# Performance work log

Hardware: AMD Instinct MI355X
Metric: run time of the kernel (lower is better)

## Reference

```python
import math
import jax, jax.numpy as jnp
from jax import lax

D_MODEL = 2048
BATCH = 4
SEQ = 2048
DEPTH = 4

GRID_W = 64
CTX_LEN = 256
HEAD_DIM = 64
D_MIX = D_MODEL
N_GROUPS = 4
GROUP_W = D_MIX // N_GROUPS
LRU_HEADS = GROUP_W // HEAD_DIM
LRU_BLOCK = GROUP_W // LRU_HEADS
LRU_CONV = 4
LRU_C = 8.0
MLA_HEADS = 8
MLA_NOPE = 64
MLA_ROPE = 32
MLA_V = GROUP_W // MLA_HEADS
MLA_Q_RANK = 384
MLA_KV_RANK = 256
DIFF_HEADS = 4
DIFF_D = 64
DIFF_V = GROUP_W // DIFF_HEADS
GQA_Q_HEADS = GROUP_W // HEAD_DIM
GQA_KV_HEADS = 2
GQA_GROUP = GQA_Q_HEADS // GQA_KV_HEADS
WINDOW = 128
D_FF = 5632
MACARON_WEIGHT = 0.5
ROPE_BASE = 10000.0
Q_BLOCK = 128
RMS_EPS = 1e-6
NEG_INF = -1e30
N_MOD = 9

COLS_LRU = 2 * GROUP_W
COLS_MLA = MLA_Q_RANK + MLA_KV_RANK + MLA_ROPE
COLS_DIFF = 2 * DIFF_HEADS * 2 * DIFF_D + DIFF_HEADS * DIFF_V
COLS_GQA = (GQA_Q_HEADS + 2 * GQA_KV_HEADS) * HEAD_DIM
N_IN = COLS_LRU + COLS_MLA + COLS_DIFF + COLS_GQA
IN_SPLITS = (COLS_LRU, COLS_LRU + COLS_MLA, COLS_LRU + COLS_MLA + COLS_DIFF)


F32 = jnp.float32


def rmsnorm(x, g):
    xf = x.astype(F32)
    y = xf * lax.rsqrt(jnp.mean(xf * xf, axis=-1, keepdims=True) + RMS_EPS)
    return (y * g.astype(F32)).astype(x.dtype)


def axial_rope_tables(rows, rot_dim):
    row = jnp.repeat(jnp.arange(rows, dtype=F32), GRID_W)
    col = jnp.tile(jnp.arange(GRID_W, dtype=F32), rows)
    per_axis = rot_dim // 2
    inv = ROPE_BASE ** (-jnp.arange(0, per_axis, 2, dtype=F32) / per_axis)
    ang = jnp.concatenate([row[:, None] * inv, col[:, None] * inv], axis=-1)
    return jnp.cos(ang), jnp.sin(ang)


def apply_rope(x, cos, sin):
    half = x.shape[-1] // 2
    xf = x.astype(F32)
    x1, x2 = xf[..., :half], xf[..., half:]
    c = cos[None, :, None, :]
    s = sin[None, :, None, :]
    return jnp.concatenate([x1 * c - x2 * s, x1 * s + x2 * c], axis=-1).astype(x.dtype)


def modulation(cvec, w_mod, b_mod):
    m = jax.nn.silu(cvec) @ w_mod + b_mod
    return jnp.split(m, N_MOD, axis=-1)


def sublayer_in(x, g_pre, shift, scale):
    return rmsnorm(x, g_pre) * (1 + scale) + shift


def sublayer_out(x, y, g_post, gate, weight):
    return x + weight * gate * rmsnorm(y, g_post)


def swiglu(h, w_in, w_out):
    g, u = jnp.split(h @ w_in, 2, axis=-1)
    return (jax.nn.silu(g) * u) @ w_out


def ffn_sublayer(x, mods, g_pre, g_post, w_in, w_out):
    shift, scale, gate = mods
    h = sublayer_in(x, g_pre, shift, scale)
    return sublayer_out(x, swiglu(h, w_in, w_out), g_post, gate, MACARON_WEIGHT)


def merge_heads(y):
    return y.reshape(y.shape[:2] + (GROUP_W,))


def blockwise(fn, q):
    bsz, n = q.shape[:2]
    nb = n // Q_BLOCK
    qb = jnp.moveaxis(q.reshape((bsz, nb, Q_BLOCK) + q.shape[2:]), 1, 0)
    out = jnp.moveaxis(lax.map(fn, qb), 0, 1)
    return out.reshape((bsz, n) + out.shape[3:])


def softmax_attend(q, k, v, scale):
    s = jnp.einsum('bqhd,bkhd->bhqk', q, k).astype(F32) * scale
    p = jax.nn.softmax(s, axis=-1).astype(v.dtype)
    return jnp.einsum('bhqk,bkhe->bqhe', p, v)


def diff_attend(q, k, v, lam, scale):
    s = jnp.einsum('bqhjd,bkhjd->bhjqk', q, k).astype(F32) * scale
    p = jax.nn.softmax(s, axis=-1)
    w = (p[:, :, 0] - lam * p[:, :, 1]).astype(v.dtype)
    return jnp.einsum('bhqk,bkhe->bqhe', w, v)


def sink_softmax(s, sink):
    col = jnp.broadcast_to(sink, s.shape[:-1] + (1,))
    return jax.nn.softmax(jnp.concatenate([col, s], axis=-1), axis=-1)[..., 1:]


def depthwise_conv_centred(u, w, b):
    y = lax.conv_general_dilated(
        u, w[:, None, :].astype(u.dtype), window_strides=(1,),
        padding=[(LRU_CONV // 2, LRU_CONV - 1 - LRU_CONV // 2)],
        dimension_numbers=('NWC', 'WIO', 'NWC'), feature_group_count=u.shape[-1])
    return y + b.astype(u.dtype)


def rglru_coeffs(u, w_g, b_g, lam):
    bsz, n, ch = u.shape
    ub = u.reshape(bsz, n, LRU_HEADS, LRU_BLOCK)
    g = jnp.einsum('bnhi,ghij->gbnhj', ub, w_g.astype(F32)).reshape(2, bsz, n, ch)
    g = g + b_g.astype(F32)[:, None, None, :]
    r = jax.nn.sigmoid(g[0])
    i = jax.nn.sigmoid(g[1])
    log_a = -LRU_C * r * jax.nn.softplus(-lam.astype(F32))
    a = jnp.exp(log_a)
    return a, jnp.sqrt(-jnp.expm1(2.0 * log_a)) * (i * u)


def linear_scan(a, b, reverse):
    def combine(p, q):
        return p[0] * q[0], q[0] * p[1] + q[1]
    return lax.associative_scan(combine, (a, b), reverse=reverse, axis=1)[1]


def rglru_mixer(cols_lat, cols_ctx, conv_w, conv_b, w_gates, b_gates, lam, ctx_out):
    xb_l, gate_l = jnp.split(cols_lat, 2, axis=-1)
    xb_c, gate_c = jnp.split(cols_ctx, 2, axis=-1)
    u_l = depthwise_conv_centred(xb_l, conv_w, conv_b).astype(F32)
    u_c = depthwise_conv_centred(xb_c, conv_w, conv_b).astype(F32)
    h_lat, h_ctx = [], []
    for d, rev in enumerate((False, True)):
        a_c, b_c = rglru_coeffs(u_c, w_gates[d], b_gates[d], lam[d])
        hc = linear_scan(a_c, b_c, rev)
        h0 = hc[:, 0] if rev else hc[:, -1]
        a_l, b_l = rglru_coeffs(u_l, w_gates[d], b_gates[d], lam[d])
        first = -1 if rev else 0
        b_l = b_l.at[:, first].add(a_l[:, first] * h0)
        h_lat.append(linear_scan(a_l, b_l, rev))
        h_ctx.append(hc)
    y_lat = ((h_lat[0] + h_lat[1]) * jax.nn.gelu(gate_l.astype(F32))).astype(cols_lat.dtype)
    y_ctx = None
    if ctx_out:
        y_ctx = ((h_ctx[0] + h_ctx[1]) * jax.nn.gelu(gate_c.astype(F32))).astype(cols_ctx.dtype)
    return y_lat, y_ctx


def mla_queries(cols, q_norm, w_qb, rope):
    bsz, n, _ = cols.shape
    q = (rmsnorm(cols[..., :MLA_Q_RANK], q_norm) @ w_qb).reshape(bsz, n, MLA_HEADS, MLA_NOPE + MLA_ROPE)
    if rope is None:
        return q
    return jnp.concatenate([q[..., :MLA_NOPE], apply_rope(q[..., MLA_NOPE:], *rope)], axis=-1)


def mla_keys_values(cols, kv_norm, w_kvb, rope):
    bsz, n, _ = cols.shape
    ckv = cols[..., MLA_Q_RANK:MLA_Q_RANK + MLA_KV_RANK]
    k_rope = cols[..., MLA_Q_RANK + MLA_KV_RANK:][:, :, None, :]
    if rope is not None:
        k_rope = apply_rope(k_rope, *rope)
    kv = (rmsnorm(ckv, kv_norm) @ w_kvb).reshape(bsz, n, MLA_HEADS, MLA_NOPE + MLA_V)
    k = jnp.concatenate([kv[..., :MLA_NOPE],
                         jnp.broadcast_to(k_rope, (bsz, n, MLA_HEADS, MLA_ROPE))], axis=-1)
    return k, kv[..., MLA_NOPE:]


def mla_mixer(cols_lat, cols_ctx, q_norm, w_qb, kv_norm, w_kvb, rope, ctx_out):
    scale = (MLA_NOPE + MLA_ROPE) ** -0.5
    k_c, v_c = mla_keys_values(cols_ctx, kv_norm, w_kvb, None)
    k_l, v_l = mla_keys_values(cols_lat, kv_norm, w_kvb, rope)
    k_all = jnp.concatenate([k_c, k_l], axis=1)
    v_all = jnp.concatenate([v_c, v_l], axis=1)
    q_l = mla_queries(cols_lat, q_norm, w_qb, rope)
    y_lat = merge_heads(blockwise(lambda qi: softmax_attend(qi, k_all, v_all, scale), q_l))
    y_ctx = None
    if ctx_out:
        q_c = mla_queries(cols_ctx, q_norm, w_qb, None)
        y_ctx = merge_heads(softmax_attend(q_c, k_c, v_c, scale))
    return y_lat, y_ctx


def diff_project(cols, rope):
    bsz, n, _ = cols.shape
    qk = DIFF_HEADS * 2 * DIFF_D
    q = cols[..., :qk].reshape(bsz, n, 2 * DIFF_HEADS, DIFF_D)
    k = cols[..., qk:2 * qk].reshape(bsz, n, 2 * DIFF_HEADS, DIFF_D)
    v = cols[..., 2 * qk:].reshape(bsz, n, DIFF_HEADS, DIFF_V)
    if rope is not None:
        q = apply_rope(q, *rope)
        k = apply_rope(k, *rope)
    shape5 = (bsz, n, DIFF_HEADS, 2, DIFF_D)
    return q.reshape(shape5), k.reshape(shape5), v


def diff_mixer(cols_lat, cols_ctx, lam_vecs, norm_g, lam_init, rope, ctx_out):
    lv = lam_vecs.astype(F32)
    lam = jnp.exp(jnp.sum(lv[0] * lv[1])) - jnp.exp(jnp.sum(lv[2] * lv[3])) + lam_init
    scale = DIFF_D ** -0.5
    q_l, k_l, v_l = diff_project(cols_lat, rope)
    q_c, k_c, v_c = diff_project(cols_ctx, None)
    k_all = jnp.concatenate([k_c, k_l], axis=1)
    v_all = jnp.concatenate([v_c, v_l], axis=1)

    def finish(o):
        return merge_heads(rmsnorm(o, norm_g) * (1.0 - lam_init))

    y_lat = finish(blockwise(lambda qi: diff_attend(qi, k_all, v_all, lam, scale), q_l))
    y_ctx = finish(diff_attend(q_c, k_c, v_c, lam, scale)) if ctx_out else None
    return y_lat, y_ctx


def gqa_project(cols, rope):
    bsz, n, _ = cols.shape
    nq = GQA_Q_HEADS * HEAD_DIM
    nk = GQA_KV_HEADS * HEAD_DIM
    q = cols[..., :nq].reshape(bsz, n, GQA_Q_HEADS, HEAD_DIM)
    k = cols[..., nq:nq + nk].reshape(bsz, n, GQA_KV_HEADS, HEAD_DIM)
    v = cols[..., nq + nk:].reshape(bsz, n, GQA_KV_HEADS, HEAD_DIM)
    if rope is not None:
        q = apply_rope(q, *rope)
        k = apply_rope(k, *rope)
    return q.reshape(bsz, n, GQA_KV_HEADS, GQA_GROUP, HEAD_DIM), k, v


def gqa_window_attend(q, k, v, kc, vc, sink, scale):
    bsz, n, hk, grp, d = q.shape
    nb = n // WINDOW
    qb = q.reshape(bsz, nb, WINDOW, hk, grp, d)

    def band(t):
        tp = jnp.pad(t, ((0, 0), (WINDOW, WINDOW), (0, 0), (0, 0)))
        tp = tp.reshape(bsz, nb + 2, WINDOW, hk, t.shape[-1])
        return jnp.concatenate([tp[:, :-2], tp[:, 1:-1], tp[:, 2:]], axis=2)

    kb, vb = band(k), band(v)
# ... rest of the reference not shown
```

## Files before the change

### kernel.hip

```cpp
#include <hip/hip_runtime.h>
#include <cstdio>
#include <cstdint>
__device__ __forceinline__ int opq_s(int x) { asm volatile("" : "+s"(x)); return x; }
__device__ __forceinline__ unsigned char* opq_p(unsigned char* x) { asm volatile("" : "+s"(x)); return x; }
__device__ __forceinline__ int tid_opaque() { int t = (int)threadIdx.x; asm volatile("" : "+v"(t)); return t; }
namespace pg8 {
#define PG8_LAS __attribute__((address_space(3)))
typedef unsigned short bf16_t;
typedef short bf16x8 __attribute__((ext_vector_type(8)));
typedef float f32x4 __attribute__((ext_vector_type(4)));
typedef unsigned u32x4 __attribute__((ext_vector_type(4)));
constexpr int BM = 256, BK = 64, HALF = 128, HTB = HALF * BK * 2  , STAGE_BYTES = 8 * HTB, NXCD = 8, WGM = 8;

__host__ __device__ __forceinline__ int lds_byte(int r, int c) { const int st = (r >> 4) * 2 + (c >> 5), rr = r & 15, cc = c & 31, ob = rr * 64 + cc * 2; return st * 1024 + (ob ^ (((ob >> 9) & 1) << 5)); }
__host__ __device__ __forceinline__ void stage_rc(int b, int& R, int& C) { const int st = b / 1024, sb = b % 1024, swz = sb ^ (((sb >> 9) & 1) << 5); R = (st >> 1) * 16 + swz / 64; C = (st & 1) * 32 + (swz % 64) / 2; }
__host__ __device__ __forceinline__ int perm32(int rho) { const int n = rho >> 4, i = rho & 15; return 8 * (i >> 2) + 4 * n + (i & 3); }

struct Unit { int pm, pn; };
struct Gemm { const bf16_t* A; const bf16_t* Bt; int M, N, K, ld; };

struct StaticOrder {
    int nM, nN, nwg, G, c;
    __host__ __device__ void init(int M, int N, int G_, int c_) { nM = M / BM; nN = N / BM; nwg = nM * nN; G = G_; c = c_; }
    __host__ __device__ bool next(int i, Unit& u) const {
// ... 136 lines not shown
typedef unsigned v4u __attribute__((ext_vector_type(4)));
typedef unsigned v2u __attribute__((ext_vector_type(2)));
typedef float f32x4 __attribute__((ext_vector_type(4)));
typedef float f32x2 __attribute__((ext_vector_type(2)));

constexpr int D = 2048, NB = 4, SEQ = 2048, CTX = 256, PB = 2304, M = NB * PB, DEPTH = 4, DFF = 5632, NIN = 4000, NINP = 4096, NMODC = 9 * D;
constexpr int NT = 512, NW = 8;
constexpr int C_XB = 0, C_GATE = 512, C_MQ = 1024, C_MKV = 1408, C_MKR = 1664, C_DQ = 1696, C_DK = 2208, C_DV = 2720, C_GQ = 3232, C_GK = 3744, C_GV = 3872;

constexpr size_t MiB = 1u << 20;
constexpr size_t WS_CTL = 0;
constexpr size_t WS_MOD = 1 * MiB;
constexpr size_t WS_ROPE = 3 * MiB;
constexpr size_t WS_WFFI = 4 * MiB;
constexpr size_t WS_WFFO = WS_WFFI + 352 * MiB;
constexpr size_t WS_WIN = WS_WFFO + 176 * MiB;
constexpr size_t WS_WOUT = WS_WIN + 64 * MiB;
constexpr size_t WS_WQB = WS_WOUT + 32 * MiB;
constexpr size_t WS_WKVB = WS_WQB + 3 * MiB;
constexpr size_t WS_WG = WS_WKVB + 2 * MiB;
constexpr size_t WS_X = WS_WG + 8 * MiB;
constexpr size_t WS_H = WS_X + 72 * MiB;
constexpr size_t WS_ACT = WS_H + 36 * MiB;
constexpr size_t WS_Y = WS_ACT + 99 * MiB;
constexpr size_t WS_COLS = WS_Y + 72 * MiB;
constexpr size_t WS_U = WS_COLS + 72 * MiB;
constexpr size_t WS_GATES = WS_U + 9 * MiB;
constexpr size_t WS_QN = WS_GATES + 72 * MiB;
constexpr size_t WS_KVN = WS_QN + 7 * MiB;
constexpr size_t WS_QUP = WS_KVN + 5 * MiB;
constexpr size_t WS_KVUP = WS_QUP + 14 * MiB;
constexpr size_t WS_QM = WS_KVUP + 18 * MiB;
constexpr size_t WS_KM = WS_QM + 14 * MiB;
constexpr size_t WS_AB = WS_KM + 14 * MiB;
constexpr size_t WS_HS = WS_AB + 72 * MiB;
constexpr size_t WS_DIFFO = WS_HS + 36 * MiB;
constexpr size_t WS_YMIX = WS_DIFFO + 36 * MiB;
constexpr size_t WS_VTD = WS_YMIX + 36 * MiB;
constexpr size_t WS_VTG = WS_VTD + 9 * MiB;
constexpr size_t WS_VTM = WS_VTG + 3 * MiB;
constexpr size_t WS_SUM = WS_VTM + 9 * MiB;
constexpr size_t WS_YP = WS_SUM + 2 * MiB;
constexpr size_t WS_END = WS_YP + 64 * MiB;

constexpr int LDS_BYTES = 147456;

struct P { const float* in[23]; float* out; unsigned char* ws; };
typedef const __attribute__((address_space(4))) P* KP;
__device__ __forceinline__ P load_P(KP kp) {
#if defined(__HIP_DEVICE_COMPILE__)
    asm volatile("" : "+s"(kp)); P r; for (int i = 0; i < 23; ++i) r.in[i] = kp->in[i]; r.out = kp->out; r.ws = kp->ws; return r;
#else
    (void)kp; return P{};
#endif
}

#define LDS_WAIT() asm volatile("s_waitcnt lgkmcnt(0)" ::: "memory")
__device__ __forceinline__ unsigned f2bf(float f) { unsigned u = __builtin_bit_cast(unsigned, f); return (u + 0x7fffu + ((u >> 16) & 1u)) >> 16; }
__device__ __forceinline__ unsigned pk2(float lo, float hi) { return f2bf(lo) | (f2bf(hi) << 16); }
__device__ __forceinline__ float bf2f(unsigned v) { return __builtin_bit_cast(float, v << 16); }
__device__ __forceinline__ float bflo(unsigned w) { return __builtin_bit_cast(float, w << 16); }
__device__ __forceinline__ float bfhi(unsigned w) { return __builtin_bit_cast(float, w & 0xffff0000u); }
template <int XM> __device__ __forceinline__ float swz_xor(float v) { return __builtin_bit_cast(float, __builtin_amdgcn_ds_swizzle(__builtin_bit_cast(int, v), (XM << 10) | 0x1f)); }
__device__ __forceinline__ void pl32swap(unsigned& a, unsigned& b) { asm volatile("s_nop 1\n\tv_permlane32_swap_b32 %0, %1\n\ts_nop 1" : "+v"(a), "+v"(b)); }
__device__ __forceinline__ float xhalf_sum(float v) { unsigned a = __builtin_bit_cast(unsigned, v), b = a; pl32swap(a, b); return __builtin_bit_cast(float, a) + __builtin_bit_cast(float, b); }
__device__ __forceinline__ float xhalf_max(float v) { unsigned a = __builtin_bit_cast(unsigned, v), b = a; pl32swap(a, b); return fmaxf(__builtin_bit_cast(float, a), __builtin_bit_cast(float, b)); }
// ... 262 lines not shown
        pg8::gemm_phase<EpiF32, OneUnit, true, true>(lds, g, S, E);
        __syncthreads();
    }
}
__device__ __forceinline__ void phase_ffn_in(const P& p, LAS unsigned char* lds, int layer, int which) {
    unsigned char* wsb = opq_p(p.ws);
    layer = opq_s(layer);
    const bool lat = (layer == DEPTH - 1) && which == 1;
    EpiSwiglu E{(bf16*)(wsb + WS_ACT), DFF};
    run_gemm(lds, (const bf16*)(wsb + WS_H), (const bf16*)(wsb + WS_WFFI) + (size_t)(layer * 2 + which) * (2 * DFF) * D, lat ? 32 : 36, 2 * DFF, D, lat, 0, E);
}
__device__ __forceinline__ void phase_ffn_out(const P& p, LAS unsigned char* lds, int layer, int which) {
    unsigned char* wsb = opq_p(p.ws);
    layer = opq_s(layer);
    const bool lat = (layer == DEPTH - 1) && which == 1;
    const bf16* A = (const bf16*)(wsb + WS_ACT); const bf16* Bt = (const bf16*)(wsb + WS_WFFO) + (size_t)(layer * 2 + which) * D * DFF;
    if (lat) { EpiF32 E{(float*)(wsb + WS_Y), D}; run_gemm(lds, A, Bt, 32, D, DFF, 1, 0, E); }
    else run_gemm_n2048_split(lds, A, Bt, DFF, (float*)(wsb + WS_Y), (float*)(wsb + WS_YP));
}
__device__ __forceinline__ void phase_inproj(const P& p, LAS unsigned char* lds, int layer) {
    unsigned char* wsb = opq_p(p.ws);
    layer = opq_s(layer);
    EpiB16 E{(bf16*)(wsb + WS_COLS), NINP};
    run_gemm(lds, (const bf16*)(wsb + WS_H), (const bf16*)(wsb + WS_WIN) + (size_t)layer * NINP * D, 36, NINP, D, 0, 0, E);
}
__device__ __forceinline__ void phase_outproj(const P& p, LAS unsigned char* lds, int layer) {
    unsigned char* wsb = opq_p(p.ws);
    layer = opq_s(layer);
    const bool lat = (layer == DEPTH - 1);
    const bf16* A = (const bf16*)(wsb + WS_YMIX); const bf16* Bt = (const bf16*)(wsb + WS_WOUT) + (size_t)layer * D * D;
    if (lat) { EpiF32 E{(float*)(wsb + WS_Y), D}; run_gemm(lds, A, Bt, 32, D, D, 1, 0, E); }
    else run_gemm_n2048_split(lds, A, Bt, D, (float*)(wsb + WS_Y), (float*)(wsb + WS_YP));
}
__device__ __forceinline__ void phase_mgemm(const P& p, LAS unsigned char* lds, int layer) {
    unsigned char* wsb = opq_p(p.ws);
    layer = opq_s(layer);
    { EpiB16 E{(bf16*)(wsb + WS_QUP), 768};
      run_gemm(lds, (const bf16*)(wsb + WS_QN), (const bf16*)(wsb + WS_WQB) + (size_t)layer * 768 * 384, 36, 768, 384, 0, 0, E); }
    __syncthreads();
    { EpiB16 E{(bf16*)(wsb + WS_KVUP), 1024};
      run_gemm(lds, (const bf16*)(wsb + WS_KVN), (const bf16*)(wsb + WS_WKVB) + (size_t)layer * 1024 * 256, 36, 1024, 256, 0, 148, E); }
    __syncthreads();
    { EpiF32 E{(float*)(wsb + WS_GATES), 2048};
      run_gemm(lds, (const bf16*)(wsb + WS_U), (const bf16*)(wsb + WS_WG) + (size_t)layer * 2048 * 512, 36, 2048, 512, 0, 0, E); }
}


__device__ __forceinline__ void transpose_tok_item(const bf16* src, int ss, bf16* dst, LAS unsigned short* scr, int lane) {
#pragma unroll
    for (int i = 0; i < 8; ++i) { const int id = lane + 64 * i, row = id >> 3, ch = id & 7;
        const v4u w = *(const v4u*)(src + (size_t)row * ss + ch * 8);
        LAS unsigned* d = (LAS unsigned*)(scr + row * 66 + ch * 8);
        d[0] = w.x; d[1] = w.y; d[2] = w.z; d[3] = w.w; }
    LDS_WAIT(); asm volatile("" ::: "memory");
#pragma unroll
    for (int i = 0; i < 8; ++i) { const int id = lane + 64 * i, e = id >> 3, ch = id & 7;
        unsigned v[8];
#pragma unroll
        for (int k = 0; k < 8; ++k) v[k] = scr[(ch * 8 + k) * 66 + e];
        v4u w; w.x = v[0] | (v[1] << 16); w.y = v[2] | (v[3] << 16); w.z = v[4] | (v[5] << 16); w.w = v[6] | (v[7] << 16);
        *(v4u*)(dst + (size_t)e * PB + ch * 8) = w; }
    LDS_WAIT(); asm volatile("" ::: "memory");
}
__device__ __forceinline__ void phase_prep(const P& p, LAS unsigned char* lds, int layer) {
    unsigned char* wsb = opq_p(p.ws);
    layer = opq_s(layer);
    const int tid = tid_opaque(), lane = tid & 63, wave = tid >> 6, G = gridDim.x, blk = blockIdx.x;
    const int gw = wave * G + blk, NGW = NW * G;
    bf16* COLS = (bf16*)(wsb + WS_COLS); bf16* U = (bf16*)(wsb + WS_U); bf16* QN = (bf16*)(wsb + WS_QN); bf16* KVN = (bf16*)(wsb + WS_KVN);
    const float* rope = (const float*)(wsb + WS_ROPE);
    const float* cw = p.in[11] + (size_t)layer * 4 * 512; const float* cb = p.in[12] + (size_t)layer * 512;
    const float* qg = p.in[16] + (size_t)layer * 384; const float* kvg = p.in[18] + (size_t)layer * 256;
    for (int row = gw; row < M; row += NGW) {
        const int pp = row % PB; const bool isctx = pp < CTX;
        const int lo = isctx ? 0 : CTX, hi = isctx ? CTX : PB;
        bf16* crow = COLS + (size_t)row * NINP;
// ... 107 lines not shown
                s += q[8 * c + 4] * bflo(w.z); s += q[8 * c + 5] * bfhi(w.z); s += q[8 * c + 6] * bflo(w.w); s += q[8 * c + 7] * bfhi(w.w); }
            bool valid = true;
            if (MODE == 1 && seg == 1) { const int rel = (key - CTX) - t; valid = (rel <= 128) && (rel >= -128); }
            if (valid) {
                const float mn = fmaxf(m, s), alpha = exp2f(m - mn), pr = exp2f(s - mn);
                l = l * alpha + pr; m = mn;
#pragma unroll
                for (int c = 0; c < DV / 8; ++c) { const v4u w = *(const v4u*)(vr + 8 * c);
                    o[8 * c + 0] = o[8 * c + 0] * alpha + pr * bflo(w.x); o[8 * c + 1] = o[8 * c + 1] * alpha + pr * bfhi(w.x);
                    o[8 * c + 2] = o[8 * c + 2] * alpha + pr * bflo(w.y); o[8 * c + 3] = o[8 * c + 3] * alpha + pr * bfhi(w.y);
                    o[8 * c + 4] = o[8 * c + 4] * alpha + pr * bflo(w.z); o[8 * c + 5] = o[8 * c + 5] * alpha + pr * bfhi(w.z);
                    o[8 * c + 6] = o[8 * c + 6] * alpha + pr * bflo(w.w); o[8 * c + 7] = o[8 * c + 7] * alpha + pr * bfhi(w.w); }
            }
        }
    }
    const float il = 1.f / l;
    if (OUTF32) { float* orow = (float*)O + (rowbase + pp) * os;
#pragma unroll
        for (int e = 0; e < DV; e += 4) *(f32x4*)(orow + e) = (f32x4){o[e] * il, o[e + 1] * il, o[e + 2] * il, o[e + 3] * il}; }
    else { bf16* orow = (bf16*)O + (rowbase + pp) * os;
#pragma unroll
        for (int e = 0; e < DV; e += 8) { v4u w; w.x = pk2(o[e] * il, o[e + 1] * il); w.y = pk2(o[e + 2] * il, o[e + 3] * il); w.z = pk2(o[e + 4] * il, o[e + 5] * il); w.w = pk2(o[e + 6] * il, o[e + 7] * il);
            *(v4u*)(orow + e) = w; } }
}


typedef short bf16x8 __attribute__((ext_vector_type(8)));
typedef float f32x16 __attribute__((ext_vector_type(16)));
__device__ __forceinline__ int crow16(int r, int hi) { return (r & 3) + 8 * (r >> 2) + 4 * hi; }

typedef __bf16 bf16x2_t __attribute__((ext_vector_type(2)));
__device__ __forceinline__ unsigned cvtpk_s(float lo, float hi) { const f32x2 v = {lo, hi}; const bf16x2_t b = __builtin_convertvector(v, bf16x2_t); return __builtin_bit_cast(unsigned, b); }
template <int DQK, int DV, int MODE, bool OUTF32>
__device__ __forceinline__ void attn_unit(LAS unsigned char* lds, const bf16* Qb, int qs, const bf16* Kb, int ks, const bf16* VTb, void* Ob, int os,
                                          int q0, int ntd, float scale, float sink, int tid_in) {
    int tid = tid_in; asm volatile("" : "+v"(tid));
    constexpr int RSK = DQK * 2 + 16, RSV = 136, KBUF = 64 * RSK, VBUF = DV * RSV, CPR = DQK / 8, NKC = 64 * CPR, NVC = DV * 8;
    constexpr int NKI = (NKC + NT - 1) / NT, NVI = NVC / NT, ND0 = DQK / 16, NDB = DV / 32;
    const int lane = tid & 63, wave = __builtin_amdgcn_readfirstlane(tid >> 6), r32 = lane & 31, hi = lane >> 5;
    int ta = 4, ntiles = ntd;
    if (MODE == 1) { if (q0 < CTX) ntiles = 4; else { const int t0 = q0 - CTX; const int lo = t0 - 128 < 0 ? 0 : t0 - 128, hh = t0 + 383 > SEQ - 1 ? SEQ - 1 : t0 + 383; ta = 4 + (lo >> 6); ntiles = 4 + ((hh >> 6) - (lo >> 6) + 1); } }
#define TILE_OF(i) ((MODE == 1 && (i) >= 4) ? ta + (i) - 4 : (i))
    const int qrow = q0 + wave * 32 + r32;
    bf16x8 qf[ND0];
#pragma unroll
    for (int d0 = 0; d0 < ND0; ++d0) qf[d0] = *(const bf16x8*)(Qb + (size_t)qrow * qs + 16 * d0 + 8 * hi);
    f32x16 o[NDB];
#pragma unroll
    for (int db = 0; db < NDB; ++db)
#pragma unroll
        for (int r = 0; r < 16; ++r) o[db][r] = 0.f;
    const float c = scale * 1.4426950408889634f;
    float m = (MODE == 1) ? sink / scale : -1e30f, l = (MODE == 1 && hi == 0) ? 1.f : 0.f;
    v4u kreg[NKI], vreg[NVI];
#pragma unroll
    for (int i_ = 0; i_ < NKI; ++i_) kreg[i_] = (v4u){0u, 0u, 0u, 0u};
#pragma unroll
    for (int i_ = 0; i_ < NVI; ++i_) vreg[i_] = (v4u){0u, 0u, 0u, 0u};
#define LOAD_TILE(tile) do { const int kb_ = (tile) * 64; \
        _Pragma("unroll") for (int i_ = 0; i_ < NKI; ++i_) { const int id_ = tid + NT * i_; if (id_ < NKC) { const int row_ = id_ / CPR, ch_ = id_ % CPR; kreg[i_] = *(const v4u*)(Kb + (size_t)(kb_ + row_) * ks + ch_ * 8); } } \
        _Pragma("unroll") for (int i_ = 0; i_ < NVI; ++i_) { const int id_ = tid + NT * i_, d_ = id_ >> 3, ch_ = id_ & 7; vreg[i_] = *(const v4u*)(VTb + (size_t)d_ * PB + kb_ + ch_ * 8); } } while (0)
#define STORE_TILE(buf) do { \
        _Pragma("unroll") for (int i_ = 0; i_ < NKI; ++i_) { const int id_ = tid + NT * i_; if (id_ < NKC) { const int row_ = id_ / CPR, ch_ = id_ % CPR; *(LAS v4u*)(lds + (buf) * KBUF + row_ * RSK + ch_ * 16) = kreg[i_]; } } \
        _Pragma("unroll") for (int i_ = 0; i_ < NVI; ++i_) { const int id_ = tid + NT * i_, d_ = id_ >> 3, ch_ = id_ & 7; LAS v2u* w_ = (LAS v2u*)(lds + 2 * KBUF + (buf) * VBUF + d_ * RSV + ch_ * 16); \
            w_[0] = (v2u){vreg[i_].x, vreg[i_].y}; w_[1] = (v2u){vreg[i_].z, vreg[i_].w}; } } while (0)
    LOAD_TILE(TILE_OF(0)); STORE_TILE(0); __syncthreads();
    for (int i = 0; i < ntiles; ++i) {
        const int cur = i & 1, tile = TILE_OF(i);
        if (i + 1 < ntiles) LOAD_TILE(TILE_OF(i + 1));
        bool active = true;
        if (MODE == 1 && i >= 4) { const int kt0 = tile * 64 - CTX, qt0 = q0 - CTX + wave * 32; active = (kt0 + 63 >= qt0 - 128) && (kt0 <= qt0 + 31 + 128); }
        if (active) {
            f32x16 p0, p1;
#pragma unroll
            for (int r = 0; r < 16; ++r) { p0[r] = 0.f; p1[r] = 0.f; }
            const LAS unsigned char* kb = lds + cur * KBUF + r32 * RSK + hi * 16;
#pragma unroll
            for (int d0 = 0; d0 < ND0; ++d0) { const bf16x8 k0 = *(const LAS bf16x8*)(kb + d0 * 32), k1 = *(const LAS bf16x8*)(kb + 32 * RSK + d0 * 32);
                p0 = __builtin_amdgcn_mfma_f32_32x32x16_bf16(k0, qf[d0], p0, 0, 0, 0); p1 = __builtin_amdgcn_mfma_f32_32x32x16_bf16(k1, qf[d0], p1, 0, 0, 0); }
            if (MODE == 1 && i >= 4) { const int rel0 = (tile * 64 - CTX) - (qrow - CTX);
#pragma unroll
                for (int r = 0; r < 16; ++r) { const int ra = rel0 + crow16(r, hi), rb = ra + 32;
                    if (ra > 128 || ra < -128) p0[r] = -1e30f; if (rb > 128 || rb < -128) p1[r] = -1e30f; } }
            float mx = fmaxf(p0[0], p1[0]);
#pragma unroll
            for (int r = 1; r < 16; ++r) mx = fmaxf(mx, fmaxf(p0[r], p1[r]));
            mx = xhalf_max(mx);
            const float mn = fmaxf(m, mx), alpha = __builtin_amdgcn_exp2f((m - mn) * c), nmc = -mn * c; m = mn;
            float sum = 0.f;
#pragma unroll
            for (int r = 0; r < 16; ++r) { p0[r] = __builtin_amdgcn_exp2f(fmaf(p0[r], c, nmc)); p1[r] = __builtin_amdgcn_exp2f(fmaf(p1[r], c, nmc)); sum += p0[r] + p1[r]; }
            l = l * alpha + sum;
            if (!__all(alpha == 1.f)) {
// ... 9 lines not shown
                else       { pw.x = cvtpk_s(p1[rb + 0], p1[rb + 1]); pw.y = cvtpk_s(p1[rb + 2], p1[rb + 3]); pw.z = cvtpk_s(p1[rb + 4], p1[rb + 5]); pw.w = cvtpk_s(p1[rb + 6], p1[rb + 7]); }
                const bf16x8 pf = __builtin_bit_cast(bf16x8, pw);
#pragma unroll
                for (int db = 0; db < NDB; ++db) { const LAS unsigned char* vp = vb + db * 32 * RSV + s * 32;
                    const v2u a0 = *(const LAS v2u*)(vp), a1 = *(const LAS v2u*)(vp + 16);
                    const bf16x8 vf = __builtin_bit_cast(bf16x8, (v4u){a0.x, a0.y, a1.x, a1.y});
                    o[db] = __builtin_amdgcn_mfma_f32_32x32x16_bf16(vf, pf, o[db], 0, 0, 0); }
                __builtin_amdgcn_sched_barrier(0); }
        }
        if (i + 1 < ntiles) STORE_TILE(cur ^ 1);
        __syncthreads();
    }
#undef LOAD_TILE
#undef STORE_TILE
#undef TILE_OF
    l = xhalf_sum(l);
    const float il = 1.f / l;
#pragma unroll
    for (int db = 0; db < NDB; ++db)
#pragma unroll
        for (int rr = 0; rr < 4; ++rr) { const int d = 32 * db + 8 * rr + 4 * hi;
            const float a = o[db][4 * rr] * il, b = o[db][4 * rr + 1] * il, cc = o[db][4 * rr + 2] * il, dd = o[db][4 * rr + 3] * il;
            if (OUTF32) *(f32x4*)((float*)Ob + (size_t)qrow * os + d) = (f32x4){a, b, cc, dd};
            else *(v2u*)((bf16*)Ob + (size_t)qrow * os + d) = (v2u){cvtpk_s(a, b), cvtpk_s(cc, dd)}; }
}

__device__ __forceinline__ void phase_att(const P& p, LAS unsigned char* lds, int layer) {
    unsigned char* wsb = opq_p(p.ws);
    layer = opq_s(layer);
    const int tid = tid_opaque(), lane = tid & 63, wave = __builtin_amdgcn_readfirstlane(tid >> 6), G = gridDim.x, blk = blockIdx.x;
    const int gw = wave * G + blk;
    const bool last = layer == DEPTH - 1;
    const bf16* COLS = (const bf16*)(wsb + WS_COLS);
    const bf16* QM = (const bf16*)(wsb + WS_QM); const bf16* KM = (const bf16*)(wsb + WS_KM);
    const bf16* VTD = (const bf16*)(wsb + WS_VTD); const bf16* VTG = (const bf16*)(wsb + WS_VTG); const bf16* VTM = (const bf16*)(wsb + WS_VTM);
    bf16* YMIX = (bf16*)(wsb + WS_YMIX); float* DIFFO = (float*)(wsb + WS_DIFFO);
    const f32x2* AB = (const f32x2*)(wsb + WS_AB);
    { f32x2* SUM = (f32x2*)(wsb + WS_SUM);
      for (int it = gw; it < NB * 2 * 36 * 8; it += NW * G) { const int g = it & 7, c = (it >> 3) % 36, dir = (it / 288) & 1, b = it / 576, ch = g * 64 + lane;
          const f32x2* ab = AB + ((size_t)dir * M + (size_t)b * PB + c * 64) * 512 + ch;
          float A = 1.f, H = 0.f;
          if (dir == 0) {
#pragma unroll 16
              for (int q = 0; q < 64; ++q) { const f32x2 cf = ab[(size_t)q * 512]; H = cf.x * H + cf.y; A *= cf.x; }
          } else {
#pragma unroll 16
              for (int q = 63; q >= 0; --q) { const f32x2 cf = ab[(size_t)q * 512]; H = cf.x * H + cf.y; A *= cf.x; }
          }
          const int ord = dir == 0 ? c : (c <= 3 ? 3 - c : 39 - c);
          SUM[(((size_t)dir * NB + b) * 40 + ord) * 512 + ch] = (f32x2){A, H}; } }
    for (int u = blk; u < 256; u += G) {
        const int xcd = u & 7, j = u >> 3, grp = xcd * 4 + (j >> 3), qb = j & 7, b = grp >> 3, hh = grp & 7, q0 = CTX + qb * 256;
        const size_t rb = (size_t)b * PB;
        attn_unit<96, 64, 0, false>(lds, QM + rb * 768 + hh * 96, 768, KM + rb * 768 + hh * 96, 768, VTM + ((size_t)b * 512 + hh * 64) * PB, YMIX + rb * 2048 + 512 + hh * 64, 2048, q0, 36, 0.10206207261596575f, 0.f, tid);
        for (int vh = 0; vh < 2; ++vh)
            attn_unit<64, 64, 0, true>(lds, COLS + rb * NINP + C_DQ + hh * 64, NINP, COLS + rb * NINP + C_DK + hh * 64, NINP, VTD + ((size_t)b * 512 + (hh >> 1) * 128 + vh * 64) * PB, DIFFO + rb * 1024 + hh * 128 + vh * 64, 1024, q0, 36, 0.125f, 0.f, tid);
        attn_unit<64, 64, 1, false>(lds, COLS + rb * NINP + C_GQ + hh * 64, NINP, COLS + rb * NINP + C_GK + (hh >> 2) * 64, NINP, VTG + ((size_t)b * 128 + (hh >> 2) * 64) * PB, YMIX + rb * 2048 + 1536 + hh * 64, 2048, q0, 0, 0.125f, p.in[22][layer * 8 + hh], tid);
    }
    if (!last) {
        for (int u = blk; u < 96; u += G) { const int kind = u >> 5, b = (u >> 3) & 3, hh = u & 7; const size_t rb = (size_t)b * PB;
            if (kind == 0) attn_unit<96, 64, 0, false>(lds, QM + rb * 768 + hh * 96, 768, KM + rb * 768 + hh * 96, 768, VTM + ((size_t)b * 512 + hh * 64) * PB, YMIX + rb * 2048 + 512 + hh * 64, 2048, 0, 4, 0.10206207261596575f, 0.f, tid);
            else if (kind == 1) { for (int vh = 0; vh < 2; ++vh) attn_unit<64, 64, 0, true>(lds, COLS + rb * NINP + C_DQ + hh * 64, NINP, COLS + rb * NINP + C_DK + hh * 64, NINP, VTD + ((size_t)b * 512 + (hh >> 1) * 128 + vh * 64) * PB, DIFFO + rb * 1024 + hh * 128 + vh * 64, 1024, 0, 4, 0.125f, 0.f, tid); }
            else attn_unit<64, 64, 1, false>(lds, COLS + rb * NINP + C_GQ + hh * 64, NINP, COLS + rb * NINP + C_GK + (hh >> 2) * 64, NINP, VTG + ((size_t)b * 128 + (hh >> 2) * 64) * PB, YMIX + rb * 2048 + 1536 + hh * 64, 2048, 0, 0, 0.125f, p.in[22][layer * 8 + hh], tid);
        }
    }
}

__device__ __forceinline__ void phase_mixfin(const P& p, LAS unsigned char* lds, int layer) {
    layer = opq_s(layer);
    unsigned char* wsb = opq_p(p.ws);
    const int tid = tid_opaque(), lane = tid & 63, wave = tid >> 6, G = gridDim.x, blk = blockIdx.x;
    const int gw = wave * G + blk, NGW = NW * G;
    const bool last = layer == DEPTH - 1;
    const bf16* COLS = (const bf16*)(wsb + WS_COLS); bf16* YMIX = (bf16*)(wsb + WS_YMIX); const float* DIFFO = (const float*)(wsb + WS_DIFFO);
    { const f32x2* AB = (const f32x2*)(wsb + WS_AB); const f32x2* SUM = (const f32x2*)(wsb + WS_SUM);
      LAS float* hf = (LAS float*)(lds + wave * 16384);
      for (int it = gw; it < NB * 36 * 8; it += NGW) { const int g = it & 7, c = (it >> 3) % 36, b = it / 288, ch = g * 64 + lane;
          if (last && c < 4) continue;
          { const f32x2* sm = SUM + (((size_t)0 * NB + b) * 40) * 512 + ch; float h = 0.f;
            for (int o = 0; o < c; ++o) { const f32x2 s = sm[(size_t)o * 512]; h = s.x * h + s.y; }
            const f32x2* ab = AB + ((size_t)0 * M + (size_t)b * PB + c * 64) * 512 + ch;
#pragma unroll 16
            for (int q = 0; q < 64; ++q) { const f32x2 cf = ab[(size_t)q * 512]; h = cf.x * h + cf.y; hf[q * 64 + lane] = h; } }
          { const int ord = c <= 3 ? 3 - c : 39 - c;
            const f32x2* sm = SUM + (((size_t)1 * NB + b) * 40) * 512 + ch; float h = 0.f;
            for (int o = 0; o < ord; ++o) { const f32x2 s = sm[(size_t)o * 512]; h = s.x * h + s.y; }
            const f32x2* ab = AB + ((size_t)1 * M + (size_t)b * PB + c * 64) * 512 + ch;
            LDS_WAIT();
#pragma unroll 8
            for (int q = 63; q >= 0; --q) { const f32x2 cf = ab[(size_t)q * 512]; h = cf.x * h + cf.y; const size_t row = (size_t)b * PB + c * 64 + q;
                const float gt = bf2f(COLS[row * NINP + C_GATE + ch]);
                YMIX[row * 2048 + ch] = (bf16)f2bf((hf[q * 64 + lane] + h) * gelu_tanh(gt)); } }
          LDS_WAIT(); } }
    const float* lv = p.in[20] + (size_t)layer * 4 * 64; const float* dg = p.in[21] + (size_t)layer * 128;
    const float lam_init = 0.8f - 0.6f * expf(-0.3f * (float)layer);
    const float lam = expf(wave_sum(lv[lane] * lv[64 + lane])) - expf(wave_sum(lv[128 + lane] * lv[192 + lane])) + lam_init;
// ... 72 lines not shown
        } else {
            XB_SPIN(xb_ld(&bar[XB_XGEN(bx)]) == gen, bar);
            __builtin_amdgcn_fence(__ATOMIC_ACQUIRE, "agent");
            asm volatile("s_waitcnt vmcnt(0)" ::: "memory");
        }
    }
    __syncthreads();
}

constexpr int CW_BAR = 4096;
constexpr size_t CTL_ZERO_BYTES = 1 * MiB;
constexpr int LDSCTL_OFF = 131072, MISC_OFF = LDSCTL_OFF + 320;

__global__ void __launch_bounds__(NT, 2) k_mega(P p) {
    extern __shared__ __attribute__((aligned(16))) unsigned char lds_raw[];
    LAS unsigned char* lds = (LAS unsigned char*)lds_raw;
    const KP kp = (KP)__builtin_amdgcn_kernarg_segment_ptr();
    for (int u = threadIdx.x; u < (LDS_BYTES - LDSCTL_OFF) / 4; u += NT) ((LAS unsigned*)(lds + LDSCTL_OFF))[u] = 0u;
    __syncthreads();
    unsigned* barw = (unsigned*)(p.ws + WS_CTL) + CW_BAR;
    XcdBarrier bar = xcd_barrier_post(barw, (volatile LAS unsigned*)(lds + MISC_OFF) + 8);
#define GB() xcd_barrier(bar)
    phase_pro1(load_P(kp), lds); GB();
    phase_pro2(load_P(kp)); GB();
    for (int l = 0; l < DEPTH; ++l) {
        for (int which = 0; which < 2; ++which) {
            phase_ffn_in(load_P(kp), lds, l, which); GB();
            phase_ffn_out(load_P(kp), lds, l, which); GB();
            phase_post(load_P(kp), l, which == 0 ? 0 : 2); GB();
            if (which == 0) {
                phase_inproj(load_P(kp), lds, l); GB();
                phase_prep(load_P(kp), lds, l); GB();
                phase_mgemm(load_P(kp), lds, l); GB();
                phase_prep2(load_P(kp), lds, l); GB();
                phase_att(load_P(kp), lds, l); GB();
                phase_mixfin(load_P(kp), lds, l); GB();
                phase_outproj(load_P(kp), lds, l); GB();
                phase_post(load_P(kp), l, 1); GB();
            }
        }
    }
#undef GB
    if (__hip_atomic_load(barw + XB_TMO, __ATOMIC_RELAXED, __HIP_MEMORY_SCOPE_AGENT) != 0u) {
        const float q = __builtin_nanf("");
        for (size_t i = (size_t)blockIdx.x * NT + threadIdx.x; i < (size_t)NB * SEQ * D; i += (size_t)gridDim.x * NT) p.out[i] = q;
    }
}

extern "C" void kernel_launch(void* const* d_in, const int* in_sizes, int n_in, void* d_out, int out_size, void* d_ws, size_t ws_size, hipStream_t stream) {
    static int grid = 0;
    if (grid == 0) {
        if (n_in != 23 || out_size != NB * SEQ * D || ws_size < WS_END) { fprintf(stderr, "kernel_launch: unexpected shapes (n_in %d out %d ws %zu need %zu)\n", n_in, out_size, ws_size, (size_t)WS_END); grid = -1; return; }
        int dev = 0, cus = 0, per_cu = 0;
        if (hipGetDevice(&dev) != hipSuccess || hipDeviceGetAttribute(&cus, hipDeviceAttributeMultiprocessorCount, dev) != hipSuccess) { grid = -1; return; }
        if (hipFuncSetAttribute((const void*)k_mega, hipFuncAttributeMaxDynamicSharedMemorySize, LDS_BYTES) != hipSuccess) { fprintf(stderr, "kernel_launch: hipFuncSetAttribute failed\n"); grid = -1; return; }
        if (hipOccupancyMaxActiveBlocksPerMultiprocessor(&per_cu, (const void*)k_mega, NT, LDS_BYTES) != hipSuccess || per_cu < 1)
            fprintf(stderr, "kernel_launch: note: occupancy query reports %d workgroups per CU\n", per_cu);
        (void)hipGetLastError();
        grid = cus;
    }
    if (grid < 0) return;
    if (hipMemsetAsync((char*)d_ws + WS_CTL, 0, CTL_ZERO_BYTES, stream) != hipSuccess) { fprintf(stderr, "kernel_launch: memset failed\n"); return; }
    P p{};
    for (int i = 0; i < 23; ++i) p.in[i] = (const float*)d_in[i];
    p.out = (float*)d_out; p.ws = (unsigned char*)d_ws;
    hipLaunchKernelGGL(k_mega, dim3(grid), dim3(NT), LDS_BYTES, stream, p);
}
// ... 1 lines not shown
```

Measured before the change: 9.648 ms.

## Fuse prep2 into GEMM epilogues and apply MLA query RoPE inside attention

Removes the phase_prep2 pass and its grid barrier. Its work moves into the epilogues of the KV-up and gate GEMMs: the RG-LRU a/b coefficients are computed and written directly, and the K-nope and V-transposed layouts are emitted directly. The MLA query RoPE is now applied in attention registers, and the rope part of K is read straight from the input-projection columns through a second K pointer. This saves a global round trip and a barrier per layer, at the cost of heavier epilogues with scattered transposed stores and extra branching in the attention K loads.

```diff
diff --git a/kernel.hip b/kernel.hip
--- a/kernel.hip
+++ b/kernel.hip
@@ -192,6 +192,7 @@
 constexpr size_t WS_KVUP = WS_QUP + 14 * MiB;
 constexpr size_t WS_QM = WS_KVUP + 18 * MiB;
 constexpr size_t WS_KM = WS_QM + 14 * MiB;
+constexpr size_t WS_KMN = WS_KM;
 constexpr size_t WS_AB = WS_KM + 14 * MiB;
 constexpr size_t WS_HS = WS_AB + 72 * MiB;
 constexpr size_t WS_DIFFO = WS_HS + 36 * MiB;
@@ -520,16 +521,66 @@
     if (lat) { EpiF32 E{(float*)(wsb + WS_Y), D}; run_gemm(lds, A, Bt, 32, D, D, 1, 0, E); }
     else run_gemm_n2048_split(lds, A, Bt, D, (float*)(wsb + WS_Y), (float*)(wsb + WS_YP));
 }
+
+__device__ __forceinline__ int lane_fresh() { unsigned ones = ~0u; asm volatile("" : "+s"(ones)); return (int)__builtin_amdgcn_mbcnt_hi(ones, __builtin_amdgcn_mbcnt_lo(ones, 0u)); }
+struct EpiLru {
+    static constexpr bool PERM = false, AFTER_DRAIN = false;
+    f32x2* AB; const bf16* U; const float* bg; const float* lam;
+    __device__ __forceinline__ void operator()(const f32x4 (&acc)[2][2][4][2], const pg8::Unit& u, int wr, int wc, int fr, int fq) const {
+        { const int ln = lane_fresh(); fr = ln & 15; fq = ln >> 4; }
+        const int dir = u.pn >> 2, ch0 = (u.pn & 3) * 128 + wc * 32 + 4 * fq, row0 = u.pm * 256 + wr * 64 + fr;
+        float br[2][4], bi[2][4], sp8[2][4];
+#pragma unroll
+        for (int n = 0; n < 2; ++n)
+#pragma unroll
+            for (int e = 0; e < 4; ++e) { const int ch = ch0 + 16 * n + e; br[n][e] = bg[(dir * 2 + 0) * 512 + ch]; bi[n][e] = bg[(dir * 2 + 1) * 512 + ch]; const float ee = __expf(-lam[dir * 512 + ch]); sp8[n][e] = 8.0f * (ee < 0.03f ? ee * (1.0f - ee * (0.5f - ee * 0.33333333f)) : __logf(1.0f + ee)); }
+#pragma unroll
+        for (int ai = 0; ai < 2; ++ai)
+#pragma unroll
+            for (int m = 0; m < 4; ++m) { const size_t row = (size_t)(row0 + ai * 128 + m * 16);
+#pragma unroll
+                for (int n = 0; n < 2; ++n) { const v2u uw = *(const v2u*)(U + row * 512 + ch0 + 16 * n);
+                    const float uu[4] = {bflo(uw.x), bfhi(uw.x), bflo(uw.y), bfhi(uw.y)};
+                    float o[8];
+#pragma unroll
+                    for (int e = 0; e < 4; ++e) { const float gr = acc[ai][0][m][n][e] + br[n][e], gi = acc[ai][1][m][n][e] + bi[n][e];
+                        const float r = __builtin_amdgcn_rcpf(1.f + __expf(-gr)), ig = __builtin_amdgcn_rcpf(1.f + __expf(-gi));
+                        const float log_a = -r * sp8[n][e], x2 = 2.0f * log_a;
+                        const float om = x2 > -0.1f ? -x2 * (1.0f + x2 * (0.5f + x2 * (0.16666667f + x2 * 0.041666667f))) : 1.0f - __expf(x2);
+                        o[2 * e] = __expf(log_a); o[2 * e + 1] = __builtin_amdgcn_sqrtf(om) * (ig * uu[e]); }
+                    f32x4* dst = (f32x4*)(AB + ((size_t)dir * M + row) * 512 + ch0 + 16 * n);
+                    dst[0] = (f32x4){o[0], o[1], o[2], o[3]}; dst[1] = (f32x4){o[4], o[5], o[6], o[7]}; } }
+    }
+};
+struct EpiKvup {
+    static constexpr bool PERM = true, AFTER_DRAIN = false;
+    bf16* KMN; bf16* VTM;
+    __device__ __forceinline__ void operator()(const f32x4 (&acc)[2][2][4][2], const pg8::Unit& u, int wr, int wc, int fr, int fq) const {
+        { const int ln = lane_fresh(); fr = ln & 15; fq = ln >> 4; }
+        const int row0 = u.pm * 256 + wr * 64 + fr, b = u.pm / 9, p0 = (u.pm % 9) * 256 + wr * 64 + fr;
+#pragma unroll
+        for (int ai = 0; ai < 2; ++ai)
+#pragma unroll
+            for (int m = 0; m < 4; ++m) { const size_t row = (size_t)(row0 + ai * 128 + m * 16); const int pp = p0 + ai * 128 + m * 16;
+#pragma unroll
+                for (int bj = 0; bj < 2; ++bj) { const int h = 2 * u.pn + bj; const f32x4 v0 = acc[ai][bj][m][0], v1 = acc[ai][bj][m][1];
+                    if (wc < 2) { v4u w; w.x = pg8::cvt_pk_bf16(v0[0], v0[1]); w.y = pg8::cvt_pk_bf16(v0[2], v0[3]); w.z = pg8::cvt_pk_bf16(v1[0], v1[1]); w.w = pg8::cvt_pk_bf16(v1[2], v1[3]);
+                        *(v4u*)(KMN + row * 512 + h * 64 + wc * 32 + 8 * fq) = w; }
+                    else { bf16* vt = VTM + ((size_t)b * 512 + h * 64 + (wc - 2) * 32 + 8 * fq) * PB + pp;
+                        vt[0 * (size_t)PB] = (bf16)f2bf(v0[0]); vt[1 * (size_t)PB] = (bf16)f2bf(v0[1]); vt[2 * (size_t)PB] = (bf16)f2bf(v0[2]); vt[3 * (size_t)PB] = (bf16)f2bf(v0[3]);
+                        vt[4 * (size_t)PB] = (bf16)f2bf(v1[0]); vt[5 * (size_t)PB] = (bf16)f2bf(v1[1]); vt[6 * (size_t)PB] = (bf16)f2bf(v1[2]); vt[7 * (size_t)PB] = (bf16)f2bf(v1[3]); } } }
+    }
+};
 __device__ __forceinline__ void phase_mgemm(const P& p, LAS unsigned char* lds, int layer) {
     unsigned char* wsb = opq_p(p.ws);
     layer = opq_s(layer);
     { EpiB16 E{(bf16*)(wsb + WS_QUP), 768};
       run_gemm(lds, (const bf16*)(wsb + WS_QN), (const bf16*)(wsb + WS_WQB) + (size_t)layer * 768 * 384, 36, 768, 384, 0, 0, E); }
     __syncthreads();
-    { EpiB16 E{(bf16*)(wsb + WS_KVUP), 1024};
+    { EpiKvup E{(bf16*)(wsb + WS_KMN), (bf16*)(wsb + WS_VTM)};
       run_gemm(lds, (const bf16*)(wsb + WS_KVN), (const bf16*)(wsb + WS_WKVB) + (size_t)layer * 1024 * 256, 36, 1024, 256, 0, 148, E); }
     __syncthreads();
-    { EpiF32 E{(float*)(wsb + WS_GATES), 2048};
+    { EpiLru E{(f32x2*)(wsb + WS_AB), (const bf16*)(wsb + WS_U), p.in[14] + (size_t)layer * 2 * 2 * 512, p.in[15] + (size_t)layer * 2 * 512};
       run_gemm(lds, (const bf16*)(wsb + WS_U), (const bf16*)(wsb + WS_WG) + (size_t)layer * 2048 * 512, 36, 2048, 512, 0, 0, E); }
 }
 
@@ -703,7 +754,7 @@
 typedef __bf16 bf16x2_t __attribute__((ext_vector_type(2)));
 __device__ __forceinline__ unsigned cvtpk_s(float lo, float hi) { const f32x2 v = {lo, hi}; const bf16x2_t b = __builtin_convertvector(v, bf16x2_t); return __builtin_bit_cast(unsigned, b); }
 template <int DQK, int DV, int MODE, bool OUTF32>
-__device__ __forceinline__ void attn_unit(LAS unsigned char* lds, const bf16* Qb, int qs, const bf16* Kb, int ks, const bf16* VTb, void* Ob, int os,
+__device__ __forceinline__ void attn_unit(LAS unsigned char* lds, const bf16* Qb, int qs, const bf16* Kb, int ks, const bf16* Kb2, int ks2, const float* ropeq, const bf16* VTb, void* Ob, int os,
                                           int q0, int ntd, float scale, float sink, int tid_in) {
     int tid = tid_in; asm volatile("" : "+v"(tid));
     constexpr int RSK = DQK * 2 + 16, RSV = 136, KBUF = 64 * RSK, VBUF = DV * RSV, CPR = DQK / 8, NKC = 64 * CPR, NVC = DV * 8;
@@ -716,6 +767,17 @@
     bf16x8 qf[ND0];
 #pragma unroll
     for (int d0 = 0; d0 < ND0; ++d0) qf[d0] = *(const bf16x8*)(Qb + (size_t)qrow * qs + 16 * d0 + 8 * hi);
+    if (DQK == 96 && ropeq != nullptr) {
+        const float* cs = ropeq + (size_t)(qrow - CTX) * 16 + 8 * hi; const float* sn = cs + SEQ * 16;
+        const f32x4 c0 = *(const f32x4*)cs, c1 = *(const f32x4*)(cs + 4), s0 = *(const f32x4*)sn, s1 = *(const f32x4*)(sn + 4);
+        float y1[8], y2[8];
+#pragma unroll
+        for (int j = 0; j < 8; ++j) { const float x1 = bf2f((unsigned short)qf[ND0 - 2][j]), x2 = bf2f((unsigned short)qf[ND0 - 1][j]);
+            const float cc = j < 4 ? c0[j] : c1[j - 4], ss = j < 4 ? s0[j] : s1[j - 4];
+            y1[j] = x1 * cc - x2 * ss; y2[j] = x1 * ss + x2 * cc; }
+        qf[ND0 - 2] = __builtin_bit_cast(bf16x8, (v4u){cvtpk_s(y1[0], y1[1]), cvtpk_s(y1[2], y1[3]), cvtpk_s(y1[4], y1[5]), cvtpk_s(y1[6], y1[7])});
+        qf[ND0 - 1] = __builtin_bit_cast(bf16x8, (v4u){cvtpk_s(y2[0], y2[1]), cvtpk_s(y2[2], y2[3]), cvtpk_s(y2[4], y2[5]), cvtpk_s(y2[6], y2[7])});
+    }
     f32x16 o[NDB];
 #pragma unroll
     for (int db = 0; db < NDB; ++db)
@@ -729,7 +791,7 @@
 #pragma unroll
     for (int i_ = 0; i_ < NVI; ++i_) vreg[i_] = (v4u){0u, 0u, 0u, 0u};
 #define LOAD_TILE(tile) do { const int kb_ = (tile) * 64; \
-        _Pragma("unroll") for (int i_ = 0; i_ < NKI; ++i_) { const int id_ = tid + NT * i_; if (id_ < NKC) { const int row_ = id_ / CPR, ch_ = id_ % CPR; kreg[i_] = *(const v4u*)(Kb + (size_t)(kb_ + row_) * ks + ch_ * 8); } } \
+        _Pragma("unroll") for (int i_ = 0; i_ < NKI; ++i_) { const int id_ = tid + NT * i_; if (id_ < NKC) { const int row_ = id_ / CPR, ch_ = id_ % CPR; kreg[i_] = (DQK == 96 && ch_ >= 8) ? *(const v4u*)(Kb2 + (size_t)(kb_ + row_) * ks2 + (ch_ - 8) * 8) : *(const v4u*)(Kb + (size_t)(kb_ + row_) * ks + ch_ * 8); } } \
         _Pragma("unroll") for (int i_ = 0; i_ < NVI; ++i_) { const int id_ = tid + NT * i_, d_ = id_ >> 3, ch_ = id_ & 7; vreg[i_] = *(const v4u*)(VTb + (size_t)d_ * PB + kb_ + ch_ * 8); } } while (0)
 #define STORE_TILE(buf) do { \
         _Pragma("unroll") for (int i_ = 0; i_ < NKI; ++i_) { const int id_ = tid + NT * i_; if (id_ < NKC) { const int row_ = id_ / CPR, ch_ = id_ % CPR; *(LAS v4u*)(lds + (buf) * KBUF + row_ * RSK + ch_ * 16) = kreg[i_]; } } \
@@ -805,7 +867,7 @@
     const int gw = wave * G + blk;
     const bool last = layer == DEPTH - 1;
     const bf16* COLS = (const bf16*)(wsb + WS_COLS);
-    const bf16* QM = (const bf16*)(wsb + WS_QM); const bf16* KM = (const bf16*)(wsb + WS_KM);
+    const bf16* QUP = (const bf16*)(wsb + WS_QUP); const bf16* KMN = (const bf16*)(wsb + WS_KMN);
     const bf16* VTD = (const bf16*)(wsb + WS_VTD); const bf16* VTG = (const bf16*)(wsb + WS_VTG); const bf16* VTM = (const bf16*)(wsb + WS_VTM);
     bf16* YMIX = (bf16*)(wsb + WS_YMIX); float* DIFFO = (float*)(wsb + WS_DIFFO);
     const f32x2* AB = (const f32x2*)(wsb + WS_AB);
@@ -825,16 +887,16 @@
     for (int u = blk; u < 256; u += G) {
         const int xcd = u & 7, j = u >> 3, grp = xcd * 4 + (j >> 3), qb = j & 7, b = grp >> 3, hh = grp & 7, q0 = CTX + qb * 256;
         const size_t rb = (size_t)b * PB;
-        attn_unit<96, 64, 0, false>(lds, QM + rb * 768 + hh * 96, 768, KM + rb * 768 + hh * 96, 768, VTM + ((size_t)b * 512 + hh * 64) * PB, YMIX + rb * 2048 + 512 + hh * 64, 2048, q0, 36, 0.10206207261596575f, 0.f, tid);
+        attn_unit<96, 64, 0, false>(lds, QUP + rb * 768 + hh * 96, 768, KMN + rb * 512 + hh * 64, 512, COLS + rb * NINP + C_MKR, NINP, (const float*)(wsb + WS_ROPE) + SEQ * 64, VTM + ((size_t)b * 512 + hh * 64) * PB, YMIX + rb * 2048 + 512 + hh * 64, 2048, q0, 36, 0.10206207261596575f, 0.f, tid);
         for (int vh = 0; vh < 2; ++vh)
-            attn_unit<64, 64, 0, true>(lds, COLS + rb * NINP + C_DQ + hh * 64, NINP, COLS + rb * NINP + C_DK + hh * 64, NINP, VTD + ((size_t)b * 512 + (hh >> 1) * 128 + vh * 64) * PB, DIFFO + rb * 1024 + hh * 128 + vh * 64, 1024, q0, 36, 0.125f, 0.f, tid);
-        attn_unit<64, 64, 1, false>(lds, COLS + rb * NINP + C_GQ + hh * 64, NINP, COLS + rb * NINP + C_GK + (hh >> 2) * 64, NINP, VTG + ((size_t)b * 128 + (hh >> 2) * 64) * PB, YMIX + rb * 2048 + 1536 + hh * 64, 2048, q0, 0, 0.125f, p.in[22][layer * 8 + hh], tid);
+            attn_unit<64, 64, 0, true>(lds, COLS + rb * NINP + C_DQ + hh * 64, NINP, COLS + rb * NINP + C_DK + hh * 64, NINP, nullptr, 0, nullptr, VTD + ((size_t)b * 512 + (hh >> 1) * 128 + vh * 64) * PB, DIFFO + rb * 1024 + hh * 128 + vh * 64, 1024, q0, 36, 0.125f, 0.f, tid);
+        attn_unit<64, 64, 1, false>(lds, COLS + rb * NINP + C_GQ + hh * 64, NINP, COLS + rb * NINP + C_GK + (hh >> 2) * 64, NINP, nullptr, 0, nullptr, VTG + ((size_t)b * 128 + (hh >> 2) * 64) * PB, YMIX + rb * 2048 + 1536 + hh * 64, 2048, q0, 0, 0.125f, p.in[22][layer * 8 + hh], tid);
     }
     if (!last) {
         for (int u = blk; u < 96; u += G) { const int kind = u >> 5, b = (u >> 3) & 3, hh = u & 7; const size_t rb = (size_t)b * PB;
-            if (kind == 0) attn_unit<96, 64, 0, false>(lds, QM + rb * 768 + hh * 96, 768, KM + rb * 768 + hh * 96, 768, VTM + ((size_t)b * 512 + hh * 64) * PB, YMIX + rb * 2048 + 512 + hh * 64, 2048, 0, 4, 0.10206207261596575f, 0.f, tid);
-            else if (kind == 1) { for (int vh = 0; vh < 2; ++vh) attn_unit<64, 64, 0, true>(lds, COLS + rb * NINP + C_DQ + hh * 64, NINP, COLS + rb * NINP + C_DK + hh * 64, NINP, VTD + ((size_t)b * 512 + (hh >> 1) * 128 + vh * 64) * PB, DIFFO + rb * 1024 + hh * 128 + vh * 64, 1024, 0, 4, 0.125f, 0.f, tid); }
-            else attn_unit<64, 64, 1, false>(lds, COLS + rb * NINP + C_GQ + hh * 64, NINP, COLS + rb * NINP + C_GK + (hh >> 2) * 64, NINP, VTG + ((size_t)b * 128 + (hh >> 2) * 64) * PB, YMIX + rb * 2048 + 1536 + hh * 64, 2048, 0, 0, 0.125f, p.in[22][layer * 8 + hh], tid);
+            if (kind == 0) attn_unit<96, 64, 0, false>(lds, QUP + rb * 768 + hh * 96, 768, KMN + rb * 512 + hh * 64, 512, COLS + rb * NINP + C_MKR, NINP, nullptr, VTM + ((size_t)b * 512 + hh * 64) * PB, YMIX + rb * 2048 + 512 + hh * 64, 2048, 0, 4, 0.10206207261596575f, 0.f, tid);
+            else if (kind == 1) { for (int vh = 0; vh < 2; ++vh) attn_unit<64, 64, 0, true>(lds, COLS + rb * NINP + C_DQ + hh * 64, NINP, COLS + rb * NINP + C_DK + hh * 64, NINP, nullptr, 0, nullptr, VTD + ((size_t)b * 512 + (hh >> 1) * 128 + vh * 64) * PB, DIFFO + rb * 1024 + hh * 128 + vh * 64, 1024, 0, 4, 0.125f, 0.f, tid); }
+            else attn_unit<64, 64, 1, false>(lds, COLS + rb * NINP + C_GQ + hh * 64, NINP, COLS + rb * NINP + C_GK + (hh >> 2) * 64, NINP, nullptr, 0, nullptr, VTG + ((size_t)b * 128 + (hh >> 2) * 64) * PB, YMIX + rb * 2048 + 1536 + hh * 64, 2048, 0, 0, 0.125f, p.in[22][layer * 8 + hh], tid);
         }
     }
 }
@@ -973,7 +1035,6 @@
                 phase_inproj(load_P(kp), lds, l); GB();
                 phase_prep(load_P(kp), lds, l); GB();
                 phase_mgemm(load_P(kp), lds, l); GB();
-                phase_prep2(load_P(kp), lds, l); GB();
                 phase_att(load_P(kp), lds, l); GB();
                 phase_mixfin(load_P(kp), lds, l); GB();
                 phase_outproj(load_P(kp), lds, l); GB();
```

Result: faster. 8.899 ms (-7.8%).
